# Kernel optimization log

Measured on AMD Instinct MI355X. Metric: run time of the kernel, lower is better.

The kernel has to match this reference:

```python
import jax, jax.numpy as jnp
from jax import lax
import numpy as np


D_MODEL = 1024
BATCH = 8
SEQ = 8192
DEPTH = 1
DEC_BATCH = 8
DEC_SEQ = 2048

GRID_W = 64
PLE_DIM = 256
POOL_WIDTH = 1024
POOL_GROUPS = 4
POOL_GROUP_WIDTH = POOL_WIDTH // POOL_GROUPS
POOL_WINDOWS = (2, 4, 8, 16)
N_Q_HEADS = 16
N_KV_HEADS = 4
HEADS_PER_KV = N_Q_HEADS // N_KV_HEADS
HEAD_DIM = 64
Q_WIDTH = N_Q_HEADS * HEAD_DIM
KV_WIDTH = N_KV_HEADS * HEAD_DIM
ROPE_AXIS_DIM = HEAD_DIM // 2
ROPE_BASE = 10000.0
Q_BLOCK = 128
EPS = 1e-6
IN_SPLITS = (POOL_WIDTH, POOL_WIDTH, Q_WIDTH, KV_WIDTH, KV_WIDTH, Q_WIDTH, D_MODEL, D_MODEL)
IN_WIDTH = sum(IN_SPLITS)
SPLIT_POINTS = tuple(int(v) for v in np.cumsum(IN_SPLITS)[:-1])


def rms_norm(x, g):
    xf = x.astype(jnp.float32)
    y = xf * lax.rsqrt(jnp.mean(xf * xf, axis=-1, keepdims=True) + EPS)
    return (y * g.astype(jnp.float32)).astype(x.dtype)


def rope_1d(x, pos):
    dim = x.shape[-1]
    freqs = ROPE_BASE ** (-jnp.arange(0, dim, 2, dtype=jnp.float32) / dim)
    ang = pos[:, None] * freqs[None, :]
    cos = jnp.cos(ang)[None, :, None, :]
    sin = jnp.sin(ang)[None, :, None, :]
    xf = x.astype(jnp.float32)
    x1, x2 = xf[..., : dim // 2], xf[..., dim // 2:]
    out = jnp.concatenate([x1 * cos - x2 * sin, x2 * cos + x1 * sin], axis=-1)
    return out.astype(x.dtype)


def axial_rope(x, pos_row, pos_col):
    return jnp.concatenate([rope_1d(x[..., :ROPE_AXIS_DIM], pos_row),
                            rope_1d(x[..., ROPE_AXIS_DIM:], pos_col)], axis=-1)


def pool_mixer(u, pool_w, pool_scale):
    B, T, _ = u.shape
    uf = u.astype(jnp.float32)
    c = jnp.concatenate([jnp.zeros((B, 1, POOL_WIDTH), jnp.float32), jnp.cumsum(uf, axis=1)], axis=1)
    t = jnp.arange(T)
    groups = []
    for gi, w in enumerate(POOL_WINDOWS):
        sl = slice(gi * POOL_GROUP_WIDTH, (gi + 1) * POOL_GROUP_WIDTH)
        lo = jnp.clip(t - w // 2, 0, T)
        hi = jnp.clip(t + w - w // 2, 0, T)
        cnt = (hi - lo).astype(jnp.float32)
        cg = c[:, :, sl]
        mean = (cg[:, hi] - cg[:, lo]) / cnt[None, :, None]
        groups.append(mean - uf[..., sl])
    pooled = jnp.stack(groups, axis=2).astype(u.dtype)
    mixed = jnp.einsum('btgc,gcd->btgd', pooled, pool_w).reshape(B, T, POOL_WIDTH)
    return mixed * pool_scale


def block_attention(q, k, v):
    B, T, _, _ = q.shape
    n_blk = T // Q_BLOCK
    scale = HEAD_DIM ** -0.5
    qb = q.reshape(B, n_blk, Q_BLOCK, N_KV_HEADS, HEADS_PER_KV, HEAD_DIM)
    qb = jnp.moveaxis(qb, 1, 0)

    def one_block(qi):
        s = jnp.einsum('bqkgd,bskd->bkgqs', qi, k, preferred_element_type=jnp.float32) * scale
        p = jax.nn.softmax(s, axis=-1)
        return jnp.einsum('bkgqs,bskd->bqkgd', p.astype(v.dtype), v)

    o = lax.map(one_block, qb)
    return jnp.moveaxis(o, 0, 1).reshape(B, T, Q_WIDTH)


def encoder_layer(x, p_i, norm_pre, w_in, pool_w, pool_scale, w_branch_a, q_norm, k_norm,
                  w_branch_b, w_out, norm_post, ple_norm, w_ple_gate, w_ple_in):
    B, T, _ = x.shape
    rows = T // GRID_W
    pos_row = jnp.repeat(jnp.arange(rows, dtype=jnp.float32), GRID_W)
    pos_col = jnp.tile(jnp.arange(GRID_W, dtype=jnp.float32), rows)

    h = rms_norm(x, norm_pre)
    u = h @ w_in
    ua, za, q, k, v, zb, ma, mb = jnp.split(u, SPLIT_POINTS, axis=-1)

    a = pool_mixer(ua, pool_w, pool_scale) * jax.nn.silu(za)
    a = a @ w_branch_a

    q = rms_norm(q.reshape(B, T, N_Q_HEADS, HEAD_DIM), q_norm)
    k = rms_norm(k.reshape(B, T, N_KV_HEADS, HEAD_DIM), k_norm)
    v = v.reshape(B, T, N_KV_HEADS, HEAD_DIM)
    q = axial_rope(q, pos_row, pos_col)
    k = axial_rope(k, pos_row, pos_col)
    b = block_attention(q, k, v) * jax.nn.silu(zb)
    b = b @ w_branch_b

    merged = jax.nn.sigmoid(ma) * a + jax.nn.sigmoid(mb) * b
    x = x + rms_norm(merged @ w_out, norm_post)

    gate = jax.nn.sigmoid(rms_norm(x, ple_norm) @ w_ple_gate)
    return x + gate * (p_i @ w_ple_in)


def trunk(x, p, norm_pre, w_in, pool_w, pool_scale, w_branch_a, q_norm, k_norm,
          w_branch_b, w_out, norm_post, ple_norm, w_ple_gate, w_ple_in):
    for i in range(DEPTH):
        x = encoder_layer(x, p[i], norm_pre[i], w_in[i], pool_w[i], pool_scale[i], w_branch_a[i],
                          q_norm[i], k_norm[i], w_branch_b[i], w_out[i], norm_post[i],
                          ple_norm[i], w_ple_gate[i], w_ple_in[i])
    return x


def setup_inputs(seed: int = 0) -> dict:
    key = jax.random.key(seed)
    ks = jax.random.split(key, 20)
    f32 = jnp.float32

    def nrm(k, shape, scale=1.0):
        return jax.random.normal(k, shape, f32) * scale

    return {
        'x_prompt': nrm(ks[0], (BATCH, SEQ, D_MODEL)),
        'x_sample': nrm(ks[1], (DEC_BATCH, DEC_SEQ, D_MODEL)),
        'p_prompt': nrm(ks[2], (DEPTH, BATCH, SEQ, PLE_DIM)),
        'p_sample': nrm(ks[3], (DEPTH, DEC_BATCH, DEC_SEQ, PLE_DIM)),
        'norm_pre': 1.0 + nrm(ks[4], (DEPTH, D_MODEL), 0.05),
        'w_in': nrm(ks[5], (DEPTH, D_MODEL, IN_WIDTH), D_MODEL ** -0.5),
        'pool_w': nrm(ks[6], (DEPTH, POOL_GROUPS, POOL_GROUP_WIDTH, POOL_GROUP_WIDTH), POOL_GROUP_WIDTH ** -0.5),
        'pool_scale': 1.0 + nrm(ks[7], (DEPTH, POOL_WIDTH), 0.05),
        'w_branch_a': nrm(ks[8], (DEPTH, POOL_WIDTH, D_MODEL), POOL_WIDTH ** -0.5),
        'q_norm': 1.0 + nrm(ks[9], (DEPTH, HEAD_DIM), 0.05),
        'k_norm': 1.0 + nrm(ks[10], (DEPTH, HEAD_DIM), 0.05),
        'w_branch_b': nrm(ks[11], (DEPTH, Q_WIDTH, D_MODEL), Q_WIDTH ** -0.5),
        'w_out': nrm(ks[12], (DEPTH, D_MODEL, D_MODEL), D_MODEL ** -0.5),
        'norm_post': 1.0 + nrm(ks[13], (DEPTH, D_MODEL), 0.05),
        'ple_norm': 1.0 + nrm(ks[14], (DEPTH, D_MODEL), 0.05),
        'w_ple_gate': nrm(ks[15], (DEPTH, D_MODEL, D_MODEL), D_MODEL ** -0.5),
        'w_ple_in': nrm(ks[16], (DEPTH, PLE_DIM, D_MODEL), PLE_DIM ** -0.5),
    }


def reference(x_prompt, x_sample, p_prompt, p_sample, norm_pre, w_in, pool_w, pool_scale, w_branch_a,
              q_norm, k_norm, w_branch_b, w_out, norm_post, ple_norm, w_ple_gate, w_ple_in):
    y_prompt = trunk(x_prompt, p_prompt, norm_pre, w_in, pool_w, pool_scale, w_branch_a, q_norm, k_norm,
                     w_branch_b, w_out, norm_post, ple_norm, w_ple_gate, w_ple_in)
    y_sample = trunk(x_sample, p_sample, norm_pre, w_in, pool_w, pool_scale, w_branch_a, q_norm, k_norm,
                     w_branch_b, w_out, norm_post, ple_norm, w_ple_gate, w_ple_in)
    return (y_prompt, y_sample)
```

## Files before the change

kernel.hip:

```cpp
#include <hip/hip_runtime.h>
#include <hip/hip_cooperative_groups.h>
#include <hip/hip_bf16.h>
#include <cstdio>
#include <cstdint>
#include <cmath>
namespace cg = cooperative_groups;

namespace pg8 {
#define PG8_LAS __attribute__((address_space(3)))
typedef unsigned short bf16_t;
typedef short bf16x8 __attribute__((ext_vector_type(8)));
typedef float f32x4 __attribute__((ext_vector_type(4)));
typedef unsigned u32x4 __attribute__((ext_vector_type(4)));
constexpr int BM = 256, BK = 64, HALF = 128, HTB = HALF * BK * 2  , STAGE_BYTES = 8 * HTB, NXCD = 8, WGM = 8;

__host__ __device__ __forceinline__ int lds_byte(int r, int c) { const int st = (r >> 4) * 2 + (c >> 5), rr = r & 15, cc = c & 31, ob = rr * 64 + cc * 2; return st * 1024 + (ob ^ (((ob >> 9) & 1) << 5)); }
__host__ __device__ __forceinline__ void stage_rc(int b, int& R, int& C) { const int st = b / 1024, sb = b % 1024, swz = sb ^ (((sb >> 9) & 1) << 5); R = (st >> 1) * 16 + swz / 64; C = (st & 1) * 32 + (swz % 64) / 2; }
__host__ __device__ __forceinline__ int perm32(int rho) { const int n = rho >> 4, i = rho & 15; return 8 * (i >> 2) + 4 * n + (i & 3); }

struct Unit { int pm, pn; };
struct Gemm { const bf16_t* A; const bf16_t* A2; const bf16_t* Bt; int lda, ldb, K, K1; size_t a_pn_off; };

struct StaticOrder {
    int nM, nN, nwg, G, c;
    __host__ __device__ void init(int M, int N, int G_, int c_) { nM = M / BM; nN = N / BM; nwg = nM * nN; G = G_; c = c_; }
    __host__ __device__ bool next(int i, Unit& u) const {
        const long L = (long)i * G + c; if (L >= nwg) return false;
        int wgid = (int)L; { const int q = nwg / NXCD, r = nwg % NXCD, xcd = wgid % NXCD, off = wgid / NXCD; wgid = (xcd < r ? xcd * (q + 1) : r * (q + 1) + (xcd - r) * q) + off; }
        const int nig = WGM * nN, gid = wgid / nig, fm = gid * WGM, gsz = (nM - fm) < WGM ? (nM - fm) : WGM;
        u.pm = fm + ((wgid % nig) % gsz); u.pn = (wgid % nig) / gsz; return true;
    }
    __device__ __forceinline__ void a_ready(const Unit&) const {}
    __device__ __forceinline__ void done(const Unit&) const {}
};

__device__ __forceinline__ unsigned cvt_pk_bf16(float lo, float hi) { unsigned r; asm volatile("v_cvt_pk_bf16_f32 %0, %1, %2" : "=v"(r) : "v"(lo), "v"(hi)); return r; }
__device__ __forceinline__ float bf_lo(unsigned w) { return __uint_as_float(w << 16); }
__device__ __forceinline__ float bf_hi(unsigned w) { return __uint_as_float(w & 0xffff0000u); }
__device__ __forceinline__ float fsigmoid(float x) { return __builtin_amdgcn_rcpf(1.0f + __builtin_amdgcn_exp2f(-1.4426950408889634f * x)); }
__device__ __forceinline__ float fsilu(float x) { return x * fsigmoid(x); }
__device__ __forceinline__ u32x4 pack8(const f32x4& v0, const f32x4& v1) { u32x4 w; w.x = cvt_pk_bf16(v0[0], v0[1]); w.y = cvt_pk_bf16(v0[2], v0[3]); w.z = cvt_pk_bf16(v1[0], v1[1]); w.w = cvt_pk_bf16(v1[2], v1[3]); return w; }
__device__ __forceinline__ void unpack8(const u32x4& w, f32x4& v0, f32x4& v1) { v0 = (f32x4){bf_lo(w.x), bf_hi(w.x), bf_lo(w.y), bf_hi(w.y)}; v1 = (f32x4){bf_lo(w.z), bf_hi(w.z), bf_lo(w.w), bf_hi(w.w)}; }

struct EpiIn {
    static constexpr bool PERM = true, AFTER_DRAIN = false, MID = false;
    bf16_t *ua, *sza, *q, *k, *v, *szb, *ma, *mb;
    __device__ __forceinline__ void operator()(const f32x4 (&acc)[2][2][4][2], const Unit& u, int wr, int wc, int fr, int fq) const {
        const int pn = u.pn; bf16_t* base; int ldc = 1024, ct; bool act = false;
        if (pn < 4) { base = ua; ct = pn; }
        else if (pn < 8) { base = sza; ct = pn - 4; act = true; }
        else if (pn < 12) { base = q; ct = pn - 8; }
        else if (pn == 12) { base = k; ct = 0; ldc = 256; }
        else if (pn == 13) { base = v; ct = 0; ldc = 256; }
        else if (pn < 18) { base = szb; ct = pn - 14; act = true; }
        else if (pn < 22) { base = ma; ct = pn - 18; }
        else { base = mb; ct = pn - 22; }
        int row0 = u.pm * BM + wr * 64 + fr, col0 = ct * BM + wc * 32 + 8 * fq; asm volatile("" : "+v"(row0), "+v"(col0));
#pragma unroll
        for (int ai = 0; ai < 2; ++ai)
#pragma unroll
            for (int m = 0; m < 4; ++m) { bf16_t* rowp = base + (size_t)(row0 + ai * HALF + m * 16) * ldc + col0;
#pragma unroll
                for (int bj = 0; bj < 2; ++bj) { f32x4 v0 = acc[ai][bj][m][0], v1 = acc[ai][bj][m][1];
                    if (act) {
#pragma unroll
                        for (int e = 0; e < 4; ++e) { v0[e] = fsilu(v0[e]); v1[e] = fsilu(v1[e]); } }
                    *(u32x4*)(rowp + bj * HALF) = pack8(v0, v1); } }
    }
};
struct EpiPlain {
    static constexpr bool PERM = true, AFTER_DRAIN = false, MID = false;
    bf16_t* O; int ldc;
    __device__ __forceinline__ void operator()(const f32x4 (&acc)[2][2][4][2], const Unit& u, int wr, int wc, int fr, int fq) const {
        int row0 = u.pm * BM + wr * 64 + fr, col0 = u.pn * BM + wc * 32 + 8 * fq; asm volatile("" : "+v"(row0), "+v"(col0));
#pragma unroll
        for (int ai = 0; ai < 2; ++ai)
#pragma unroll
            for (int m = 0; m < 4; ++m) { bf16_t* rowp = O + (size_t)(row0 + ai * HALF + m * 16) * ldc + col0;
#pragma unroll
                for (int bj = 0; bj < 2; ++bj) *(u32x4*)(rowp + bj * HALF) = pack8(acc[ai][bj][m][0], acc[ai][bj][m][1]); }
    }
};
struct EpiMerge {
    static constexpr bool PERM = true, AFTER_DRAIN = false, MID = true;
    bf16_t* O; const bf16_t* ma; const bf16_t* mb;
    __device__ __forceinline__ void mid(f32x4 (&acc)[2][2][4][2], const Unit& u, int wr, int wc, int fr, int fq) const {
        int row0 = u.pm * BM + wr * 64 + fr, col0 = u.pn * BM + wc * 32 + 8 * fq;
        asm volatile("" : "+v"(row0), "+v"(col0));
#pragma unroll
        for (int ai = 0; ai < 2; ++ai) {
            u32x4 aw[4][2], bw[4][2];
#pragma unroll
            for (int m = 0; m < 4; ++m) { const size_t off = (size_t)(row0 + ai * HALF + m * 16) * 1024 + col0;
#pragma unroll
                for (int bj = 0; bj < 2; ++bj) { aw[m][bj] = *(const u32x4*)(ma + off + bj * HALF); bw[m][bj] = *(const u32x4*)(mb + off + bj * HALF); } }
#pragma unroll
            for (int m = 0; m < 4; ++m)
#pragma unroll
                for (int bj = 0; bj < 2; ++bj) { f32x4 a0, a1, b0, b1; unpack8(aw[m][bj], a0, a1); unpack8(bw[m][bj], b0, b1);
#pragma unroll
                    for (int e = 0; e < 4; ++e) {
                        const float ea0 = __builtin_amdgcn_exp2f(-1.4426950408889634f * a0[e]), ea1 = __builtin_amdgcn_exp2f(-1.4426950408889634f * a1[e]);
                        const float eb0 = __builtin_amdgcn_exp2f(-1.4426950408889634f * fmaxf(b0[e], -60.f)), eb1 = __builtin_amdgcn_exp2f(-1.4426950408889634f * fmaxf(b1[e], -60.f));
                        acc[ai][bj][m][0][e] *= (1.0f + eb0) * __builtin_amdgcn_rcpf(1.0f + ea0);
                        acc[ai][bj][m][1][e] *= (1.0f + eb1) * __builtin_amdgcn_rcpf(1.0f + ea1); } }
#pragma unroll
            for (int m = 0; m < 4; ++m) asm volatile("" : "+v"(acc[ai][0][m][0]), "+v"(acc[ai][0][m][1]), "+v"(acc[ai][1][m][0]), "+v"(acc[ai][1][m][1]) :: "memory");
        }
    }
    __device__ __forceinline__ void operator()(const f32x4 (&acc)[2][2][4][2], const Unit& u, int wr, int wc, int fr, int fq) const {
        int row0 = u.pm * BM + wr * 64 + fr, col0 = u.pn * BM + wc * 32 + 8 * fq; asm volatile("" : "+v"(row0), "+v"(col0));
#pragma unroll
        for (int ai = 0; ai < 2; ++ai)
#pragma unroll
            for (int m = 0; m < 4; ++m) { const size_t off = (size_t)(row0 + ai * HALF + m * 16) * 1024 + col0;
#pragma unroll
                for (int bj = 0; bj < 2; ++bj) { const u32x4 bw = *(const u32x4*)(mb + off + bj * HALF); f32x4 b0, b1; unpack8(bw, b0, b1); f32x4 v0 = acc[ai][bj][m][0], v1 = acc[ai][bj][m][1];
#pragma unroll
                    for (int e = 0; e < 4; ++e) { v0[e] *= fsigmoid(fmaxf(b0[e], -60.f)); v1[e] *= fsigmoid(fmaxf(b1[e], -60.f)); }
                    *(u32x4*)(O + off + bj * HALF) = pack8(v0, v1); } }
    }
};
struct EpiFinal {
    static constexpr bool PERM = true, AFTER_DRAIN = false, MID = false;
    float* out; const bf16_t* x1b; const bf16_t* pe; const float* r2;
    __device__ __forceinline__ void operator()(const f32x4 (&acc)[2][2][4][2], const Unit& u, int wr, int wc, int fr, int fq) const {
        int row0 = u.pm * BM + wr * 64 + fr, col0 = u.pn * BM + wc * 32 + 8 * fq; asm volatile("" : "+v"(row0), "+v"(col0));
#pragma unroll
        for (int ai = 0; ai < 2; ++ai)
#pragma unroll
            for (int m = 0; m < 4; ++m) { const int row = row0 + ai * HALF + m * 16; const size_t off = (size_t)row * 1024 + col0; const float rs = r2[row];
#pragma unroll
                for (int bj = 0; bj < 2; ++bj) { const u32x4 pw = *(const u32x4*)(pe + off + bj * HALF), xw = *(const u32x4*)(x1b + off + bj * HALF);
                    f32x4 p0, p1, x0, x1; unpack8(pw, p0, p1); unpack8(xw, x0, x1);
                    float* op = out + off + bj * HALF;
                    f32x4 g0 = acc[ai][bj][m][0], g1 = acc[ai][bj][m][1];
#pragma unroll
                    for (int e = 0; e < 4; ++e) { g0[e] = x0[e] + fsigmoid(rs * g0[e]) * p0[e]; g1[e] = x1[e] + fsigmoid(rs * g1[e]) * p1[e]; }
                    *(f32x4*)op = g0; *(f32x4*)(op + 4) = g1; } }
    }
};
struct DupOrder {
    StaticOrder S; int dup;
    __device__ void init(int M_, int N_, int G_, int c_, int dup_) { S.init(M_, N_, G_, c_); dup = dup_; }
    __device__ bool next(int i, Unit& u) const { if (dup > 1) { const int rounds = S.nwg / S.G; if (i >= dup * rounds) return false; i %= rounds; } return S.next(i, u); }
    __device__ __forceinline__ void a_ready(const Unit&) const {}
    __device__ __forceinline__ void done(const Unit&) const {}
};
template <class Epi, class Sched, bool ALIGN_EPI = false, bool SP2 = false>
__device__ __forceinline__ void gemm_phase(PG8_LAS unsigned char* lds, const Gemm g, const Sched& S, const Epi& E) {
    const int tid = threadIdx.x, wid = __builtin_amdgcn_readfirstlane(tid >> 6), lane = tid & 63, wr = wid >> 2, wc = wid & 3, fr = lane & 15, fq = lane >> 4;
    const int nt = g.K / BK, nth = g.K1 / BK;
    unsigned voffA[2], voffB[2];
#pragma unroll
    for (int i = 0; i < 2; ++i) { int R, C; stage_rc(tid * 16 + i * 8192, R, C); const int Rb = Epi::PERM ? ((R & ~31) + perm32(R & 31)) : R;
        voffA[i] = (unsigned)(R * g.lda + C) * 2u; voffB[i] = (unsigned)(Rb * g.ldb + C) * 2u; }
    const size_t kstep = (size_t)(BK * 2);
    const size_t hstepA = (size_t)HALF * g.lda * 2, hstepB = (size_t)HALF * g.ldb * 2;
    const size_t tstepA = 2 * hstepA, tstepB = 2 * hstepB;
    const unsigned ldsw = (unsigned)wid * 1024u;
    const int aoff = lds_byte(wr * 64 + fr, fq * 8), boff = lds_byte(wc * 32 + fr, fq * 8);
#define PG8_SA(b, h) (((b) * 2 + (h)) * HTB)
#define PG8_SB(b, h) ((4 + (b) * 2 + (h)) * HTB)
#define PG8_STAGE(bufoff, gbase, voff) do { _Pragma("unroll") for (int _i = 0; _i < 2; ++_i) \
        __builtin_amdgcn_global_load_lds((const unsigned*)((const char*)(gbase) + (voff)[_i]), (PG8_LAS unsigned*)(lds + (bufoff) + ldsw + _i * 8192), 16, 0, 0); } while (0)
#define PG8_LDA(dst, b, h) do { _Pragma("unroll") for (int m = 0; m < 4; ++m) _Pragma("unroll") for (int k = 0; k < 2; ++k) dst[m][k] = *(const PG8_LAS bf16x8*)(lds + PG8_SA(b, h) + aoff + m * 2048 + k * 1024); } while (0)
#define PG8_LDB(dst, b, h) do { _Pragma("unroll") for (int n = 0; n < 2; ++n) _Pragma("unroll") for (int k = 0; k < 2; ++k) dst[n][k] = *(const PG8_LAS bf16x8*)(lds + PG8_SB(b, h) + boff + n * 2048 + k * 1024); } while (0)
#define PG8_MMA(ai, bj, At, Bt) do { __builtin_amdgcn_s_setprio(1); _Pragma("unroll") for (int m = 0; m < 4; ++m) _Pragma("unroll") for (int n = 0; n < 2; ++n) _Pragma("unroll") for (int k = 0; k < 2; ++k) \
        acc[ai][bj][m][n] = __builtin_amdgcn_mfma_f32_16x16x32_bf16(Bt[n][k], At[m][k], acc[ai][bj][m][n], 0, 0, 0); __builtin_amdgcn_s_setprio(0); } while (0)
#define PG8_WAIT_V(n) asm volatile("s_waitcnt vmcnt(" #n ")" ::: "memory")
#define PG8_WAIT_L(n) asm volatile("s_waitcnt lgkmcnt(" #n ")" ::: "memory")
#define PG8_BAR __builtin_amdgcn_s_barrier()
#define PG8_SCHED __builtin_amdgcn_sched_barrier(0)
    Unit cur, nxt; int ui = 0;
    if (!S.next(0, cur)) return;
    f32x4 acc[2][2][4][2];
#pragma unroll
    for (int a = 0; a < 2; ++a)
#pragma unroll
        for (int b = 0; b < 2; ++b)
#pragma unroll
            for (int m = 0; m < 4; ++m)
#pragma unroll
                for (int n = 0; n < 2; ++n) acc[a][b][m][n] = (f32x4){0.f, 0.f, 0.f, 0.f};
    bf16x8 At[4][2], B0[2][2], B1[2][2];
    const char* cA = (const char*)g.A + (size_t)cur.pm * tstepA + (size_t)cur.pn * g.a_pn_off; const char* cA2 = (const char*)g.A2 + (size_t)cur.pm * tstepA; const char* cB = (const char*)g.Bt + (size_t)cur.pn * tstepB;
    S.a_ready(cur);
    if constexpr (SP2) {
        PG8_STAGE(PG8_SB(0, 0), cB, voffB); PG8_STAGE(PG8_SB(0, 1), cB + hstepB, voffB); PG8_STAGE(PG8_SA(0, 0), cA, voffA); PG8_STAGE(PG8_SA(0, 1), cA + hstepA, voffA);
        if (wr == 1) PG8_BAR;
        PG8_WAIT_V(2); PG8_BAR;
        PG8_STAGE(PG8_SB(1, 0), cB + kstep, voffB); PG8_STAGE(PG8_SA(1, 0), cA + kstep, voffA); PG8_STAGE(PG8_SB(1, 1), cB + hstepB + kstep, voffB);
        PG8_WAIT_V(6); PG8_BAR;
    } else {
        PG8_STAGE(PG8_SB(0, 0), cB, voffB); PG8_STAGE(PG8_SA(0, 0), cA, voffA); PG8_STAGE(PG8_SB(0, 1), cB + hstepB, voffB); PG8_STAGE(PG8_SA(0, 1), cA + hstepA, voffA);
        if (wr == 1) PG8_BAR;
        PG8_WAIT_V(4); PG8_BAR;
        PG8_STAGE(PG8_SB(1, 0), cB + kstep, voffB); PG8_STAGE(PG8_SA(1, 0), cA + kstep, voffA); PG8_STAGE(PG8_SB(1, 1), cB + hstepB + kstep, voffB);
        PG8_WAIT_V(6); PG8_BAR;
    }
    for (;;) {
        const bool has_next = S.next(ui + 1, nxt);
        const char* nA = has_next ? (const char*)g.A + (size_t)nxt.pm * tstepA + (size_t)nxt.pn * g.a_pn_off : cA; const char* nA2 = has_next ? (const char*)g.A2 + (size_t)nxt.pm * tstepA : cA2; const char* nB = has_next ? (const char*)g.Bt + (size_t)nxt.pn * tstepB : cB;
        for (int t = 0; t < nt; t += 2) {
            const bool last = (t == nt - 2);
            if constexpr (Epi::MID) { if (t == nth) E.mid(acc, cur, wr, wc, fr, fq); }
            const char* a1 = (t + 1 < nth) ? cA + (size_t)(t + 1) * kstep : cA2 + (size_t)(t + 1 - nth) * kstep;
            const char* a2 = last ? nA : ((t + 2 < nth) ? cA + (size_t)(t + 2) * kstep : cA2 + (size_t)(t + 2 - nth) * kstep); const char* b2 = last ? nB : cB + (size_t)(t + 2) * kstep;
            const char* a3 = a2 + kstep; const char* b3 = b2 + kstep;
            if (last && has_next) S.a_ready(nxt);
            if constexpr (SP2) {
            PG8_LDB(B0, 0, 0); PG8_LDB(B1, 0, 1); PG8_SCHED; PG8_LDA(At, 0, 0); PG8_STAGE(PG8_SA(1, 1), a1 + hstepA, voffA);
            PG8_WAIT_V(8); PG8_WAIT_L(0); PG8_BAR; PG8_MMA(0, 0, At, B0); PG8_MMA(0, 1, At, B1); PG8_BAR; PG8_SCHED;
            PG8_LDA(At, 0, 1); PG8_STAGE(PG8_SB(0, 0), b2, voffB); PG8_STAGE(PG8_SB(0, 1), b2 + hstepB, voffB); PG8_STAGE(PG8_SA(0, 0), a2, voffA);
            PG8_WAIT_V(8); PG8_WAIT_L(0); PG8_BAR; PG8_MMA(1, 0, At, B0); PG8_MMA(1, 1, At, B1); PG8_BAR; PG8_SCHED;
            PG8_LDB(B0, 1, 0); PG8_LDB(B1, 1, 1); PG8_SCHED; PG8_LDA(At, 1, 0); PG8_STAGE(PG8_SA(0, 1), a2 + hstepA, voffA);
            PG8_WAIT_V(8); PG8_WAIT_L(0); PG8_BAR; PG8_MMA(0, 0, At, B0); PG8_MMA(0, 1, At, B1); PG8_BAR; PG8_SCHED;
            PG8_LDA(At, 1, 1); PG8_STAGE(PG8_SB(1, 0), b3, voffB); PG8_STAGE(PG8_SB(1, 1), b3 + hstepB, voffB); PG8_STAGE(PG8_SA(1, 0), a3, voffA);
            PG8_WAIT_V(8); PG8_WAIT_L(0); PG8_BAR; PG8_MMA(1, 0, At, B0); PG8_MMA(1, 1, At, B1); PG8_BAR; PG8_SCHED;
            } else {
            PG8_LDB(B0, 0, 0); PG8_SCHED; PG8_LDA(At, 0, 0); PG8_STAGE(PG8_SA(1, 1), a1 + hstepA, voffA);
            PG8_WAIT_L(8); PG8_BAR; PG8_WAIT_L(0); PG8_MMA(0, 0, At, B0); PG8_BAR; PG8_SCHED;
            PG8_LDB(B1, 0, 1); PG8_STAGE(PG8_SB(0, 0), b2, voffB);
            PG8_BAR; PG8_WAIT_L(0); PG8_MMA(0, 1, At, B1); PG8_BAR;
            PG8_LDA(At, 0, 1); PG8_STAGE(PG8_SA(0, 0), a2, voffA);
            PG8_BAR; PG8_WAIT_L(0); PG8_MMA(1, 0, At, B0); PG8_BAR; PG8_SCHED;
            PG8_STAGE(PG8_SB(0, 1), b2 + hstepB, voffB);
            PG8_WAIT_V(6); PG8_BAR; PG8_MMA(1, 1, At, B1); PG8_BAR;
            PG8_LDB(B0, 1, 0); PG8_SCHED; PG8_LDA(At, 1, 0); PG8_STAGE(PG8_SA(0, 1), a2 + hstepA, voffA);
            PG8_WAIT_L(8); PG8_BAR; PG8_WAIT_L(0); PG8_MMA(0, 0, At, B0); PG8_BAR; PG8_SCHED;
            PG8_LDB(B1, 1, 1); PG8_STAGE(PG8_SB(1, 0), b3, voffB);
            PG8_BAR; PG8_WAIT_L(0); PG8_MMA(0, 1, At, B1); PG8_BAR;
            PG8_LDA(At, 1, 1); PG8_STAGE(PG8_SA(1, 0), a3, voffA);
            PG8_BAR; PG8_WAIT_L(0); PG8_MMA(1, 0, At, B0); PG8_BAR; PG8_SCHED;
            PG8_STAGE(PG8_SB(1, 1), b3 + hstepB, voffB);
            PG8_WAIT_V(6); PG8_BAR; PG8_MMA(1, 1, At, B1); PG8_BAR;
            }
        }
        if constexpr (ALIGN_EPI) { if (wr == 0) PG8_BAR; }
        if constexpr (!Epi::AFTER_DRAIN) { E(acc, cur, wr, wc, fr, fq); S.done(cur); }
        if (!has_next) break;
#pragma unroll
        for (int a = 0; a < 2; ++a)
#pragma unroll
            for (int b = 0; b < 2; ++b)
#pragma unroll
                for (int m = 0; m < 4; ++m)
#pragma unroll
                    for (int n = 0; n < 2; ++n) acc[a][b][m][n] = (f32x4){0.f, 0.f, 0.f, 0.f};
        cur = nxt; cA = nA; cA2 = nA2; cB = nB; ++ui;
        if constexpr (ALIGN_EPI) { if (wr == 1) PG8_BAR; }
    }
    PG8_WAIT_V(0);
    if constexpr (!ALIGN_EPI) { if (wr == 0) PG8_BAR; }
    PG8_BAR;
    if constexpr (Epi::AFTER_DRAIN) { E.fused(acc, cur, wr, wc, fr, fq, lds, wid, lane); S.done(cur); }
#undef PG8_SA
#undef PG8_SB
#undef PG8_STAGE
#undef PG8_LDA
#undef PG8_LDB
#undef PG8_MMA
#undef PG8_WAIT_V
#undef PG8_WAIT_L
#undef PG8_BAR
#undef PG8_SCHED
}
}

namespace attn_body {
using bf16=__hip_bfloat16;
using bf16x8=__attribute__((ext_vector_type(8)))short;
using s16x4=__attribute__((ext_vector_type(4)))short;
// ... 259 lines not shown
constexpr size_t WS_WPLE = 24 * MiB;
constexpr size_t WS_PBF = 26 * MiB;
constexpr size_t WS_RA = 80 * MiB;
constexpr size_t WS_RB = 240 * MiB;
constexpr size_t WS_RC = 400 * MiB;
constexpr size_t WS_RD = 560 * MiB;
constexpr size_t WS_RE = 720 * MiB;
constexpr size_t WS_RK = 880 * MiB;
constexpr size_t WS_RV = 920 * MiB;
constexpr size_t WS_END = 960 * MiB;

constexpr int RING_BYTES = 131072;
constexpr int LDS_BYTES = 147456;
constexpr int MISC_OFF = LDS_BYTES - 256;

#define GAS __attribute__((address_space(1)))
#define LAS __attribute__((address_space(3)))
typedef unsigned short bf16;
typedef unsigned v4u __attribute__((ext_vector_type(4)));
typedef unsigned v2u __attribute__((ext_vector_type(2)));
typedef float f32x4 __attribute__((ext_vector_type(4)));
#define LDS_WAIT() asm volatile("s_waitcnt lgkmcnt(0)" ::: "memory")
#define VM_WAIT() asm volatile("s_waitcnt vmcnt(0)" ::: "memory")
__device__ __forceinline__ unsigned pk2(float lo, float hi) { return pg8::cvt_pk_bf16(lo, hi); }
__device__ __forceinline__ float blo(unsigned w) { return __uint_as_float(w << 16); }
__device__ __forceinline__ float bhi(unsigned w) { return __uint_as_float(w & 0xffff0000u); }

#define XB_TMO      128
#define XB_XCNT(j)  (256  + 64 * (j))
#define XB_XSUB(j)  (1280 + 64 * (j))
#define XB_XGEN(j)  (2304 + 64 * (j))
#define XB_TOP      3328
#define XB_TOPGEN   3392
#define XCD_BAR_WORDS 3456
#define XB_SPIN_CAP (1u << 18)

__device__ __forceinline__ unsigned xb_ld(unsigned* p)              { return __hip_atomic_load(p, __ATOMIC_RELAXED, __HIP_MEMORY_SCOPE_AGENT); }
__device__ __forceinline__ unsigned xb_add(unsigned* p, unsigned v) { return __hip_atomic_fetch_add(p, v, __ATOMIC_RELAXED, __HIP_MEMORY_SCOPE_AGENT); }
__device__ __forceinline__ unsigned xb_xcc_id() { return (unsigned)__builtin_amdgcn_s_getreg((3 << 11) | 20) & 0xFu; }
#define XB_SPIN(cond, bar) do { unsigned _sp = 0; while (cond) { __builtin_amdgcn_s_sleep(1); \
    if ((++_sp & 255u) == 0u) { if (xb_ld(&(bar)[XB_TMO])) break; if (_sp > XB_SPIN_CAP) { atomicAdd(&(bar)[XB_TMO], 1u); break; } } } } while (0)

struct XcdBarrier {
    unsigned* bar; unsigned x;
    volatile LAS unsigned* st;
};

__device__ __forceinline__ XcdBarrier xcd_barrier_post(unsigned* bar, volatile LAS unsigned* st) {
    XcdBarrier b; b.bar = bar; b.x = xb_xcc_id(); b.st = st;
    if (threadIdx.x == 0) (void)xb_add(&bar[XB_XCNT(b.x)], 1u);
    return b;
}
__device__ __forceinline__ void xcd_barrier_complete(unsigned* bar, unsigned x, unsigned& nloc, unsigned& nx) {
    const unsigned G = gridDim.x * gridDim.y * gridDim.z;
    unsigned sum, cnt, mine, sp = 0u;
    for (;;) {
        sum = 0u; cnt = 0u; mine = 0u;
#pragma unroll
        for (unsigned j = 0; j < 16; ++j) { const unsigned c = xb_ld(&bar[XB_XCNT(j)]); sum += c; cnt += (c > 0u) ? 1u : 0u; mine = (j == x) ? c : mine; }
        if (sum == G) break;
        __builtin_amdgcn_s_sleep(1);
        if ((++sp & 255u) == 0u) { if (xb_ld(&bar[XB_TMO])) break; if (sp > XB_SPIN_CAP) { atomicAdd(&bar[XB_TMO], 1u); break; } }
    }
    nloc = mine > 0u ? mine : 1u; nx = cnt > 0u ? cnt : 1u;
}

__device__ __forceinline__ void xcd_barrier(const XcdBarrier& b) {
    asm volatile("s_waitcnt vmcnt(0)" ::: "memory");
    __syncthreads();
    if (threadIdx.x == 0) {
        unsigned* bar = b.bar;
        __builtin_amdgcn_s_waitcnt(0);
        unsigned nloc = b.st[0], nx = b.st[1];
        if (nloc == 0u) { xcd_barrier_complete(bar, b.x, nloc, nx); b.st[0] = nloc; b.st[1] = nx; }
        const unsigned old = xb_add(&bar[XB_XSUB(b.x)], 1u);
        const unsigned gen = old / nloc;
        if (old + 1u == (gen + 1u) * nloc) {
            __builtin_amdgcn_fence(__ATOMIC_RELEASE, "agent");
            asm volatile("s_waitcnt vmcnt(0)" ::: "memory");
            const unsigned og = xb_add(&bar[XB_TOP], 1u);
            const unsigned tg = og / nx;
            if (og + 1u == (tg + 1u) * nx) xb_add(&bar[XB_TOPGEN], 1u);
            else XB_SPIN(xb_ld(&bar[XB_TOPGEN]) == tg, bar);
            __builtin_amdgcn_fence(__ATOMIC_ACQUIRE, "agent");
            xb_add(&bar[XB_XGEN(b.x)], 1u);
            asm volatile("s_waitcnt vmcnt(0)" ::: "memory");
        } else {
            XB_SPIN(xb_ld(&bar[XB_XGEN(b.x)]) == gen, bar);
            __builtin_amdgcn_fence(__ATOMIC_ACQUIRE, "agent");
            asm volatile("s_waitcnt vmcnt(0)" ::: "memory");
        }
    }
    __syncthreads();
}

struct Args {
    const float *x_p, *x_s, *p_p, *p_s, *norm_pre, *w_in, *pool_w, *pool_scale, *w_a, *q_norm, *k_norm, *w_b, *w_out, *norm_post, *ple_norm, *w_gate, *w_ple;
    float* out; unsigned char* ws; int ph_lo, ph_hi;
};

__device__ __forceinline__ float wave_sum(float v) {
#pragma unroll
    for (int o = 1; o < 64; o <<= 1) v += __shfl_xor(v, o);
    return v;
}
__device__ __forceinline__ void p0_transpose_item(const float* W, int K, int N, bf16* WT, int row_off, int ldt, int koff, LAS float* scr, int item, int lane, const float* kscale = nullptr) {
    const int nblk = N / 32, kb = item / nblk, nb = item % nblk, k0 = 64 * kb, n0 = 32 * nb;
#pragma unroll 8
    for (int i = 0; i < 32; ++i) { const int kk = 2 * i + (lane >> 5); float wv = W[(size_t)(k0 + kk) * N + n0 + (lane & 31)]; if (kscale) wv *= kscale[k0 + kk]; scr[kk * 33 + (lane & 31)] = wv; }
    LDS_WAIT(); asm volatile("" ::: "memory");
    const int c = lane & 7;
#pragma unroll
    for (int j = 0; j < 4; ++j) { const int n = (lane >> 3) + 8 * j; const LAS float* s = scr + (8 * c) * 33 + n;
        v4u o; o.x = pk2(s[0 * 33], s[1 * 33]); o.y = pk2(s[2 * 33], s[3 * 33]); o.z = pk2(s[4 * 33], s[5 * 33]); o.w = pk2(s[6 * 33], s[7 * 33]);
        *(GAS v4u*)(WT + (size_t)(row_off + n0 + n) * ldt + koff + k0 + 8 * c) = o; }
    LDS_WAIT(); asm volatile("" ::: "memory");
}
__device__ __forceinline__ const float* xrow_ptr(const Args& a, int m) { return m < MP ? a.x_p + (size_t)m * D : a.x_s + (size_t)(m - MP) * D; }

__device__ __forceinline__ void phase0(const Args& a, LAS unsigned char* lds, int vcu, int G) {
    int tid = threadIdx.x; asm volatile("" : "+v"(tid));
    const int lane = tid & 63, wave = __builtin_amdgcn_readfirstlane(tid >> 6);
    LAS float* scr = (LAS float*)(lds + wave * 16384);
    const int gw = vcu * NWAVES + wave, NGW = G * NWAVES;
    unsigned char* ws = a.ws;
    {
        LAS float* At = (LAS float*)lds; LAS float* Bt = (LAS float*)(lds + 64 * 257 * 4 + 64);
        bf16* WT = (bf16*)(ws + WS_WIN);
        for (int tile = vcu; tile < 256; tile += G) {
            const int kb = tile >> 4, g = (tile >> 2) & 3, db = tile & 3, k0 = 64 * kb, d0 = 64 * db;
#pragma unroll
            for (int i = 0; i < 8; ++i) { const int row = (tid >> 6) + 8 * i, c4 = tid & 63;
                const f32x4 v = *(const GAS f32x4*)(a.w_in + (size_t)(k0 + row) * INW + g * 256 + 4 * c4);
                LAS float* d = At + row * 257 + 4 * c4; d[0] = v.x; d[1] = v.y; d[2] = v.z; d[3] = v.w; }
#pragma unroll
            for (int i = 0; i < 8; ++i) { const int c = (tid >> 4) + 32 * i, c4 = tid & 15;
                *(LAS f32x4*)(Bt + c * 64 + 4 * c4) = *(const GAS f32x4*)(a.pool_w + (size_t)g * 65536 + (size_t)c * 256 + d0 + 4 * c4); }
            __syncthreads();
            float acc[8];
#pragma unroll
            for (int j = 0; j < 8; ++j) acc[j] = 0.f;
#pragma unroll 4
            for (int c = 0; c < 256; ++c) { const float av = At[lane * 257 + c]; const f32x4 b0 = *(const LAS f32x4*)(Bt + c * 64 + wave * 8), b1 = *(const LAS f32x4*)(Bt + c * 64 + wave * 8 + 4);
                acc[0] += av * b0.x; acc[1] += av * b0.y; acc[2] += av * b0.z; acc[3] += av * b0.w; acc[4] += av * b1.x; acc[5] += av * b1.y; acc[6] += av * b1.z; acc[7] += av * b1.w; }
#pragma unroll
            for (int j = 0; j < 8; ++j) WT[(size_t)(g * 256 + d0 + wave * 8 + j) * D + k0 + lane] = (bf16)(pk2(acc[j], 0.f) & 0xffffu);
            __syncthreads();
        }
    }
    constexpr int I_IN = (D / 64) * ((INW - 1024) / 32), I_SQ = (D / 64) * (D / 32), I_PLE = (PLE / 64) * (D / 32);
    constexpr int NITEMS = I_IN + 4 * I_SQ + I_PLE;
    for (int it = gw; it < NITEMS; it += NGW) {
        int r = it;
        if (r < I_IN) { const int kb = r / 176, nb = 32 + r % 176; p0_transpose_item(a.w_in, D, INW, (bf16*)(ws + WS_WIN), 0, D, 0, scr, kb * (INW / 32) + nb, lane); continue; } r -= I_IN;
        if (r < I_SQ) { p0_transpose_item(a.w_a, D, D, (bf16*)(ws + WS_WAB), 0, 2048, 0, scr, r, lane); continue; } r -= I_SQ;
        if (r < I_SQ) { p0_transpose_item(a.w_b, D, D, (bf16*)(ws + WS_WAB), 0, 2048, 1024, scr, r, lane); continue; } r -= I_SQ;
        if (r < I_SQ) { p0_transpose_item(a.w_out, D, D, (bf16*)(ws + WS_WO), 0, D, 0, scr, r, lane); continue; } r -= I_SQ;
        if (r < I_SQ) { p0_transpose_item(a.w_gate, D, D, (bf16*)(ws + WS_WG), 0, D, 0, scr, r, lane, a.ple_norm); continue; } r -= I_SQ;
        p0_transpose_item(a.w_ple, PLE, D, (bf16*)(ws + WS_WPLE), 0, PLE, 0, scr, r, lane);
    }
    f32x4 gpre[4];
#pragma unroll
    for (int j = 0; j < 4; ++j) gpre[j] = ((const GAS f32x4*)a.norm_pre)[lane + 64 * j];
    bf16* H = (bf16*)(ws + WS_RA); bf16* PB = (bf16*)(ws + WS_PBF);
    for (int m = gw; m < M; m += NGW) {
        const GAS f32x4* xr = (const GAS f32x4*)xrow_ptr(a, m) + lane;
        f32x4 v[4]; float s = 0.f;
#pragma unroll
        for (int j = 0; j < 4; ++j) { v[j] = xr[64 * j]; s += (v[j].x * v[j].x + v[j].y * v[j].y) + (v[j].z * v[j].z + v[j].w * v[j].w); }
        const float rstd = 1.0f / sqrtf(wave_sum(s) * (1.f / D) + EPS);
        GAS v2u* o8 = (GAS v2u*)(H + (size_t)m * D) + lane;
#pragma unroll
        for (int j = 0; j < 4; ++j) { const f32x4 y = v[j] * rstd * gpre[j]; o8[64 * j] = (v2u){pk2(y.x, y.y), pk2(y.z, y.w)}; }
        const float* prow = m < MP ? a.p_p + (size_t)m * PLE : a.p_s + (size_t)(m - MP) * PLE;
        const f32x4 pv = ((const GAS f32x4*)prow)[lane];
        ((GAS v2u*)(PB + (size_t)m * PLE))[lane] = (v2u){pk2(pv.x, pv.y), pk2(pv.z, pv.w)};
    }
}

__device__ __forceinline__ void normrope16(bf16* ptr, int t, int qd, const float* gain, float scale) {
    const v4u w0 = ((const GAS v4u*)ptr)[0], w1 = ((const GAS v4u*)ptr)[1];
    float av[16];
    av[0] = blo(w0.x); av[1] = bhi(w0.x); av[2] = blo(w0.y); av[3] = bhi(w0.y); av[4] = blo(w0.z); av[5] = bhi(w0.z); av[6] = blo(w0.w); av[7] = bhi(w0.w);
    av[8] = blo(w1.x); av[9] = bhi(w1.x); av[10] = blo(w1.y); av[11] = bhi(w1.y); av[12] = blo(w1.z); av[13] = bhi(w1.z); av[14] = blo(w1.w); av[15] = bhi(w1.w);
    float ss = 0.f;
#pragma unroll
    for (int i = 0; i < 16; ++i) ss += av[i] * av[i];
    ss += __shfl_xor(ss, 1); ss += __shfl_xor(ss, 2);
    const float rstd = 1.0f / sqrtf(ss * (1.f / 64.f) + EPS);
    const float pos = (qd < 2) ? (float)(t >> 6) : (float)(t & 63);
    const float sgn = (qd & 1) ? 1.f : -1.f;
    float o[16];
#pragma unroll
    for (int i4 = 0; i4 < 4; ++i4) { const f32x4 g = ((const GAS f32x4*)(gain + qd * 16))[i4];
        av[4 * i4 + 0] *= rstd * g.x; av[4 * i4 + 1] *= rstd * g.y; av[4 * i4 + 2] *= rstd * g.z; av[4 * i4 + 3] *= rstd * g.w; }
#pragma unroll
    for (int i = 0; i < 16; ++i) {
        const float pr = __shfl_xor(av[i], 1);
        const float freq = __builtin_amdgcn_exp2f(-(float)i * 0.83048202372184058696f);
        float rev = pos * freq * 0.15915494309189533577f; rev = __builtin_amdgcn_fractf(rev);
        const float sn = __builtin_amdgcn_sinf(rev), cs = __builtin_amdgcn_cosf(rev);
        o[i] = (av[i] * cs + sgn * pr * sn) * scale;
    }
    v4u r0, r1;
    r0.x = pk2(o[0], o[1]); r0.y = pk2(o[2], o[3]); r0.z = pk2(o[4], o[5]); r0.w = pk2(o[6], o[7]);
    r1.x = pk2(o[8], o[9]); r1.y = pk2(o[10], o[11]); r1.z = pk2(o[12], o[13]); r1.w = pk2(o[14], o[15]);
    ((GAS v4u*)ptr)[0] = r0; ((GAS v4u*)ptr)[1] = r1;
}
__device__ __forceinline__ int tok_of_row(int m) { return m < MP ? (m & (TP - 1)) : (m & (TS - 1)); }
__device__ __forceinline__ void phase2(const Args& a, int vcu, int G) {
    int tid = threadIdx.x; asm volatile("" : "+v"(tid));
    const int lane = tid & 63, wave = __builtin_amdgcn_readfirstlane(tid >> 6);
    bf16* K = (bf16*)(a.ws + WS_RK);
    const int gw = vcu * NWAVES + wave, NGW = G * NWAVES;
    for (int m4 = gw; m4 < M / 4; m4 += NGW) { const int m = m4 * 4 + (lane >> 4); normrope16(K + (size_t)m * 256 + (lane & 15) * 16, tok_of_row(m), lane & 3, a.k_norm, 1.0f); }
}
template <int W> __device__ __forceinline__ void pool_item(const bf16* Z, const bf16* SZA, bf16* AO, const float* pscale, int g, int rb, int cc, int rsub) {
    const f32x4 ps0 = *(const GAS f32x4*)(pscale + g * 256 + cc * 8), ps1 = *(const GAS f32x4*)(pscale + g * 256 + cc * 8 + 4);
    constexpr int half = W / 2;
#pragma unroll 1
    for (int rr = 0; rr < 4; ++rr) {
        const int m = rb * 64 + rr * 16 + rsub;
        const int T = m < MP ? TP : TS, s0 = m < MP ? (m & ~(TP - 1)) : (m & ~(TS - 1)), t = m - s0;
        const bf16* colp = Z + (size_t)s0 * D + g * 256 + cc * 8;
        v4u wv[W];
#pragma unroll
        for (int i = 0; i < W; ++i) { const int sidx = t - half + i; const int sc = min(max(sidx, 0), T - 1); wv[i] = *(const GAS v4u*)(colp + (size_t)sc * D); }
        const v4u gz = *(const GAS v4u*)(SZA + (size_t)m * D + g * 256 + cc * 8);
        float acc[8];
#pragma unroll
        for (int e = 0; e < 8; ++e) acc[e] = 0.f;
#pragma unroll
        for (int i = 0; i < W; ++i) { const int sidx = t - half + i; const float wgt = (sidx >= 0 && sidx < T) ? 1.f : 0.f; const v4u w = wv[i];
            acc[0] += wgt * blo(w.x); acc[1] += wgt * bhi(w.x); acc[2] += wgt * blo(w.y); acc[3] += wgt * bhi(w.y); acc[4] += wgt * blo(w.z); acc[5] += wgt * bhi(w.z); acc[6] += wgt * blo(w.w); acc[7] += wgt * bhi(w.w); }
        const v4u own = wv[half];
        const int lo = max(t - half, 0), hi = min(t + half, T);
        const float inv = 1.0f / (float)(hi - lo);
        v4u o; o.x = pk2((acc[0] * inv - blo(own.x)) * ps0.x * blo(gz.x), (acc[1] * inv - bhi(own.x)) * ps0.y * bhi(gz.x));
        o.y = pk2((acc[2] * inv - blo(own.y)) * ps0.z * blo(gz.y), (acc[3] * inv - bhi(own.y)) * ps0.w * bhi(gz.y));
        o.z = pk2((acc[4] * inv - blo(own.z)) * ps1.x * blo(gz.z), (acc[5] * inv - bhi(own.z)) * ps1.y * bhi(gz.z));
        o.w = pk2((acc[6] * inv - blo(own.w)) * ps1.z * blo(gz.w), (acc[7] * inv - bhi(own.w)) * ps1.w * bhi(gz.w));
        *(GAS v4u*)(AO + (size_t)m * D + g * 256 + cc * 8) = o;
    }
}
__device__ __forceinline__ void pool_tail(const Args& a, int vcu, int G) {
    int tid = threadIdx.x; asm volatile("" : "+v"(tid));
    unsigned char* ws = a.ws;
    const bf16* Z = (const bf16*)(ws + WS_RB); const bf16* SZA = (const bf16*)(ws + WS_RC); bf16* AO = (bf16*)(ws + WS_RA);
    const int cc = tid & 31, rsub = tid >> 5;
    for (int it = vcu; it < (M / 64) * 4; it += G) {
        const int g = it & 3, rb = it >> 2;
        if (g == 0) pool_item<2>(Z, SZA, AO, a.pool_scale, g, rb, cc, rsub);
        else if (g == 1) pool_item<4>(Z, SZA, AO, a.pool_scale, g, rb, cc, rsub);
        else if (g == 2) pool_item<8>(Z, SZA, AO, a.pool_scale, g, rb, cc, rsub);
        else pool_item<16>(Z, SZA, AO, a.pool_scale, g, rb, cc, rsub);
    }
}

__device__ __forceinline__ void phase6(const Args& a, int vcu, int G) {
    int tid = threadIdx.x; asm volatile("" : "+v"(tid));
    const int lane = tid & 63, wave = __builtin_amdgcn_readfirstlane(tid >> 6);
    unsigned char* ws = a.ws;
    const bf16* Y = (const bf16*)(ws + WS_RA); bf16* X1 = (bf16*)(ws + WS_RB); float* R2 = (float*)(ws + WS_R2);
    const int gw = vcu * NWAVES + wave, NGW = G * NWAVES;
    f32x4 gpost[4];
#pragma unroll
    for (int j = 0; j < 4; ++j) gpost[j] = ((const GAS f32x4*)a.norm_post)[lane + 64 * j];
    for (int m = gw; m < M; m += NGW) {
        const GAS f32x4* xr = (const GAS f32x4*)xrow_ptr(a, m) + lane;
        const GAS v2u* yr = (const GAS v2u*)(Y + (size_t)m * D) + lane;
        f32x4 xv[4], yv[4]; float s = 0.f;
#pragma unroll
        for (int j = 0; j < 4; ++j) { xv[j] = xr[64 * j]; const v2u w = yr[64 * j]; yv[j] = (f32x4){blo(w.x), bhi(w.x), blo(w.y), bhi(w.y)};
            s += (yv[j].x * yv[j].x + yv[j].y * yv[j].y) + (yv[j].z * yv[j].z + yv[j].w * yv[j].w); }
        const float rstd = 1.0f / sqrtf(wave_sum(s) * (1.f / D) + EPS);
        float s2 = 0.f;
        GAS v2u* o8 = (GAS v2u*)(X1 + (size_t)m * D) + lane;
#pragma unroll
        for (int j = 0; j < 4; ++j) { xv[j] = xv[j] + yv[j] * rstd * gpost[j]; o8[64 * j] = (v2u){pk2(xv[j].x, xv[j].y), pk2(xv[j].z, xv[j].w)};
            s2 += (xv[j].x * xv[j].x + xv[j].y * xv[j].y) + (xv[j].z * xv[j].z + xv[j].w * xv[j].w); }
        const float rstd2 = 1.0f / sqrtf(wave_sum(s2) * (1.f / D) + EPS);
        if (lane == 0) R2[m] = rstd2;
    }
}

__device__ __forceinline__ bool attn_next(int i, int vcu, int G, long& qrow0, long& kvrow0, int& NT, int& h) {
    int samp, b, qb;
    if (G == 256) {
        if (i >= 20) return false;
        const int x = vcu >> 5, j = vcu & 31; b = x;
        if (i < 16) { samp = 0; h = (i >> 2) * 4 + (i & 3); qb = j; }
        else { samp = 1; h = (i - 16) * 4 + (j >> 3); qb = j & 7; }
    } else {
        const int uid = vcu + i * G; if (uid >= 5120) return false;
        if (uid < 4096) { samp = 0; b = uid >> 9; h = (uid >> 5) & 15; qb = uid & 31; }
        else { const int r = uid - 4096; samp = 1; b = r >> 7; h = (r >> 3) & 15; qb = r & 7; }
    }
    if (!samp) { kvrow0 = (long)b * TP; NT = TP / 64; } else { kvrow0 = (long)MP + (long)b * TS; NT = TS / 64; }
    qrow0 = kvrow0 + qb * 256;
    return true;
}

__global__ void __launch_bounds__(NWAVES * 64, 2) fwd_megakernel(Args args) {
    extern __shared__ __attribute__((aligned(16))) unsigned char lds_raw[];
    LAS unsigned char* lds = (LAS unsigned char*)lds_raw;
    const int G = gridDim.x; const int bx = blockIdx.x; const int vcu = (G % 8 == 0) ? (bx % 8) * (G / 8) + bx / 8 : bx;
    cg::grid_group grid = cg::this_grid();
// ... 107 lines not shown
```

Before: 4.993 ms.

## Precompute merge gate ratios in input GEMM epilogue via interleaved weight columns

Reorders the w_in weight columns for the last two output slices so that each 256-wide tile holds matching 128-column chunks of both gate inputs. The input-GEMM epilogue then computes the sigmoid ratio and sigmoid gate directly and stores them in place of the raw pre-activations. The merge GEMM's mid and final epilogues become a plain multiply by the loaded values, with no exp or reciprocal. This moves transcendental work out of the merge GEMM's critical path, at the cost of a more complex weight permutation and a slightly different rounding point.

After: 4.920 ms. About the same (-1.5%).

```diff
diff --git a/kernel.hip b/kernel.hip
--- a/kernel.hip
+++ b/kernel.hip
@@ -53,8 +53,20 @@
         else if (pn == 12) { base = k; ct = 0; ldc = 256; }
         else if (pn == 13) { base = v; ct = 0; ldc = 256; }
         else if (pn < 18) { base = szb; ct = pn - 14; act = true; }
-        else if (pn < 22) { base = ma; ct = pn - 18; }
-        else { base = mb; ct = pn - 22; }
+        else {
+            int row0 = u.pm * BM + wr * 64 + fr, col0 = (pn - 18) * HALF + wc * 32 + 8 * fq; asm volatile("" : "+v"(row0), "+v"(col0));
+#pragma unroll
+            for (int ai = 0; ai < 2; ++ai)
+#pragma unroll
+                for (int m = 0; m < 4; ++m) { const size_t off = (size_t)(row0 + ai * HALF + m * 16) * 1024 + col0; f32x4 r0, r1, s0, s1;
+#pragma unroll
+                    for (int e = 0; e < 4; ++e) {
+                        const float ea0 = __builtin_amdgcn_exp2f(-1.4426950408889634f * acc[ai][0][m][0][e]), ea1 = __builtin_amdgcn_exp2f(-1.4426950408889634f * acc[ai][0][m][1][e]);
+                        const float eb0 = __builtin_amdgcn_exp2f(-1.4426950408889634f * fmaxf(acc[ai][1][m][0][e], -60.f)), eb1 = __builtin_amdgcn_exp2f(-1.4426950408889634f * fmaxf(acc[ai][1][m][1][e], -60.f));
+                        s0[e] = __builtin_amdgcn_rcpf(1.0f + eb0); s1[e] = __builtin_amdgcn_rcpf(1.0f + eb1);
+                        r0[e] = (1.0f + eb0) * __builtin_amdgcn_rcpf(1.0f + ea0); r1[e] = (1.0f + eb1) * __builtin_amdgcn_rcpf(1.0f + ea1); }
+                    *(u32x4*)(ma + off) = pack8(r0, r1); *(u32x4*)(mb + off) = pack8(s0, s1); }
+            return; }
         int row0 = u.pm * BM + wr * 64 + fr, col0 = ct * BM + wc * 32 + 8 * fq; asm volatile("" : "+v"(row0), "+v"(col0));
 #pragma unroll
         for (int ai = 0; ai < 2; ++ai)
@@ -83,27 +95,21 @@
 };
 struct EpiMerge {
     static constexpr bool PERM = true, AFTER_DRAIN = false, MID = true;
-    bf16_t* O; const bf16_t* ma; const bf16_t* mb;
+    bf16_t* O; const bf16_t* rt; const bf16_t* sb;
     __device__ __forceinline__ void mid(f32x4 (&acc)[2][2][4][2], const Unit& u, int wr, int wc, int fr, int fq) const {
         int row0 = u.pm * BM + wr * 64 + fr, col0 = u.pn * BM + wc * 32 + 8 * fq;
         asm volatile("" : "+v"(row0), "+v"(col0));
 #pragma unroll
         for (int ai = 0; ai < 2; ++ai) {
-            u32x4 aw[4][2], bw[4][2];
+            u32x4 rw[4][2];
 #pragma unroll
             for (int m = 0; m < 4; ++m) { const size_t off = (size_t)(row0 + ai * HALF + m * 16) * 1024 + col0;
 #pragma unroll
-                for (int bj = 0; bj < 2; ++bj) { aw[m][bj] = *(const u32x4*)(ma + off + bj * HALF); bw[m][bj] = *(const u32x4*)(mb + off + bj * HALF); } }
+                for (int bj = 0; bj < 2; ++bj) rw[m][bj] = *(const u32x4*)(rt + off + bj * HALF); }
 #pragma unroll
             for (int m = 0; m < 4; ++m)
 #pragma unroll
-                for (int bj = 0; bj < 2; ++bj) { f32x4 a0, a1, b0, b1; unpack8(aw[m][bj], a0, a1); unpack8(bw[m][bj], b0, b1);
-#pragma unroll
-                    for (int e = 0; e < 4; ++e) {
-                        const float ea0 = __builtin_amdgcn_exp2f(-1.4426950408889634f * a0[e]), ea1 = __builtin_amdgcn_exp2f(-1.4426950408889634f * a1[e]);
-                        const float eb0 = __builtin_amdgcn_exp2f(-1.4426950408889634f * fmaxf(b0[e], -60.f)), eb1 = __builtin_amdgcn_exp2f(-1.4426950408889634f * fmaxf(b1[e], -60.f));
-                        acc[ai][bj][m][0][e] *= (1.0f + eb0) * __builtin_amdgcn_rcpf(1.0f + ea0);
-                        acc[ai][bj][m][1][e] *= (1.0f + eb1) * __builtin_amdgcn_rcpf(1.0f + ea1); } }
+                for (int bj = 0; bj < 2; ++bj) { f32x4 r0, r1; unpack8(rw[m][bj], r0, r1); acc[ai][bj][m][0] *= r0; acc[ai][bj][m][1] *= r1; }
 #pragma unroll
             for (int m = 0; m < 4; ++m) asm volatile("" : "+v"(acc[ai][0][m][0]), "+v"(acc[ai][0][m][1]), "+v"(acc[ai][1][m][0]), "+v"(acc[ai][1][m][1]) :: "memory");
         }
@@ -115,10 +121,8 @@
 #pragma unroll
             for (int m = 0; m < 4; ++m) { const size_t off = (size_t)(row0 + ai * HALF + m * 16) * 1024 + col0;
 #pragma unroll
-                for (int bj = 0; bj < 2; ++bj) { const u32x4 bw = *(const u32x4*)(mb + off + bj * HALF); f32x4 b0, b1; unpack8(bw, b0, b1); f32x4 v0 = acc[ai][bj][m][0], v1 = acc[ai][bj][m][1];
-#pragma unroll
-                    for (int e = 0; e < 4; ++e) { v0[e] *= fsigmoid(fmaxf(b0[e], -60.f)); v1[e] *= fsigmoid(fmaxf(b1[e], -60.f)); }
-                    *(u32x4*)(O + off + bj * HALF) = pack8(v0, v1); } }
+                for (int bj = 0; bj < 2; ++bj) { const u32x4 bw = *(const u32x4*)(sb + off + bj * HALF); f32x4 b0, b1; unpack8(bw, b0, b1);
+                    *(u32x4*)(O + off + bj * HALF) = pack8(acc[ai][bj][m][0] * b0, acc[ai][bj][m][1] * b1); } }
     }
 };
 struct EpiFinal {
@@ -684,7 +688,9 @@
     constexpr int NITEMS = I_IN + 4 * I_SQ + I_PLE;
     for (int it = gw; it < NITEMS; it += NGW) {
         int r = it;
-        if (r < I_IN) { const int kb = r / 176, nb = 32 + r % 176; p0_transpose_item(a.w_in, D, INW, (bf16*)(ws + WS_WIN), 0, D, 0, scr, kb * (INW / 32) + nb, lane); continue; } r -= I_IN;
+        if (r < I_IN) { const int kb = r / 176, nb = 32 + r % 176; const int n0 = 32 * nb; int roff = 0;
+            if (n0 >= 4608) { const int c = (n0 - 4608) & 1023, isb = (n0 - 4608) >> 10; roff = 4608 + 256 * (c >> 7) + 128 * isb + (c & 127) - n0; }
+            p0_transpose_item(a.w_in, D, INW, (bf16*)(ws + WS_WIN), roff, D, 0, scr, kb * (INW / 32) + nb, lane); continue; } r -= I_IN;
         if (r < I_SQ) { p0_transpose_item(a.w_a, D, D, (bf16*)(ws + WS_WAB), 0, 2048, 0, scr, r, lane); continue; } r -= I_SQ;
         if (r < I_SQ) { p0_transpose_item(a.w_b, D, D, (bf16*)(ws + WS_WAB), 0, 2048, 1024, scr, r, lane); continue; } r -= I_SQ;
         if (r < I_SQ) { p0_transpose_item(a.w_out, D, D, (bf16*)(ws + WS_WO), 0, D, 0, scr, r, lane); continue; } r -= I_SQ;
```
